# Performance work log

Hardware: AMD Instinct MI355X
Metric: run time of the kernel (lower is better)

Reference implementation:

```python
import jax, jax.numpy as jnp
from jax import lax

D_MODEL = 1024
BATCH = 8
SEQ = 2048
DEPTH = 2
DEC_BATCH = 128
DEC_SEQ = 1
PAST_LEN = 16384

N_MIXERS = 4
D_MIX = D_MODEL
D_GROUP = D_MIX // N_MIXERS
D_IN_PROJ = 8 * D_GROUP
GMLP_HEADS = 4
GMLP_HEAD_DIM = D_GROUP // GMLP_HEADS
CHUNK = 128
CONF_WIDTH = 31
SC_WIDTH = 3
POOL_WINDOWS = (2, 4, 8, 16)
POOL_GROUPS = len(POOL_WINDOWS)
POOL_GROUP_DIM = D_GROUP // POOL_GROUPS
POOL_BUF = max(POOL_WINDOWS) - 1
MEM_LEN = 256
XATTN_HEADS = 4
XATTN_HEAD_DIM = D_MODEL // XATTN_HEADS
D_FF = 4 * D_MODEL
EPS = 1e-6


def rms_norm(x, g):
    xf = x.astype(jnp.float32)
    y = xf * lax.rsqrt(jnp.mean(xf * xf, axis=-1, keepdims=True) + EPS)
    return (y * g.astype(jnp.float32)).astype(x.dtype)


def layer_norm(x, g, b):
    xf = x.astype(jnp.float32)
    xc = xf - jnp.mean(xf, axis=-1, keepdims=True)
    y = xc * lax.rsqrt(jnp.mean(xc * xc, axis=-1, keepdims=True) + EPS)
    return (y * g.astype(jnp.float32) + b.astype(jnp.float32)).astype(x.dtype)


def causal_depthwise_conv(buf, x, w):
    xx = jnp.concatenate([buf.astype(x.dtype), x], axis=1)
    out = lax.conv_general_dilated(xx, w[:, None, :].astype(x.dtype), window_strides=(1,), padding='VALID',
                                   dimension_numbers=('NWC', 'WIO', 'NWC'), feature_group_count=x.shape[-1])
    return out, xx[:, -(w.shape[0] - 1):]


def chunk_spatial_gate(v, ws, bs):
    bsz, t, c = v.shape
    n_chunks = -(-t // CHUNK)
    vp = jnp.pad(v, ((0, 0), (0, n_chunks * CHUNK - t), (0, 0)))
    vp = vp.reshape(bsz, n_chunks, CHUNK, GMLP_HEADS, GMLP_HEAD_DIM)
    mask = jnp.tril(jnp.ones((CHUNK, CHUNK), dtype=bool))
    wsm = jnp.where(mask[None], ws, jnp.zeros_like(ws)).astype(v.dtype)
    z = jnp.einsum('hts,bcshd->bcthd', wsm, vp) + bs.T.astype(v.dtype)[None, None, :, :, None]
    return z.reshape(bsz, n_chunks * CHUNK, c)[:, :t]


def multiscale_pool(buf, x, pos0, w_pool, scale):
    bsz, t, c = x.shape
    xx = jnp.concatenate([buf.astype(x.dtype), x], axis=1)
    cs = jnp.cumsum(xx.astype(jnp.float32), axis=1)
    cs = jnp.concatenate([jnp.zeros((bsz, 1, c), jnp.float32), cs], axis=1)
    ends = cs[:, POOL_BUF + 1:POOL_BUF + 1 + t]
    pos = pos0 + jnp.arange(t, dtype=jnp.int32)
    outs = []
    for g, w in enumerate(POOL_WINDOWS):
        lo, hi = g * POOL_GROUP_DIM, (g + 1) * POOL_GROUP_DIM
        starts = cs[:, POOL_BUF + 1 - w:POOL_BUF + 1 - w + t, lo:hi]
        cnt = jnp.minimum(w, pos + 1).astype(jnp.float32)[None, :, None]
        outs.append((ends[..., lo:hi] - starts) / cnt)
    pooled = (jnp.concatenate(outs, axis=-1) - x.astype(jnp.float32)).astype(x.dtype)
    pooled = pooled.reshape(bsz, t, POOL_GROUPS, POOL_GROUP_DIM)
    y = jnp.einsum('btgc,gcd->btgd', pooled, w_pool).reshape(bsz, t, c) * scale
    return y, xx[:, -POOL_BUF:]


def token_mixers(h, buf_glu, buf_short, buf_pool, pos0, w_in, gmlp_ln_g, gmlp_ln_b, gmlp_ws, gmlp_bs,
                 conf_dw, conf_dw_b, conf_ln_g, conf_ln_b, sc_dw, pool_w, pool_scale, mix_out_g, w_out):
    bsz, t, _ = h.shape
    z = h @ w_in
    u, v, glu_a, glu_g, sc_b, sc_c, sc_x, pool_x = jnp.split(z, 8, axis=-1)
    vn = layer_norm(v, gmlp_ln_g, gmlp_ln_b)
    y_a = u * chunk_spatial_gate(vn, gmlp_ws, gmlp_bs)
    glu = glu_a * jax.nn.sigmoid(glu_g)
    conv_b, new_glu = causal_depthwise_conv(buf_glu, glu, conf_dw)
    y_b = jax.nn.silu(layer_norm(conv_b + conf_dw_b, conf_ln_g, conf_ln_b))
    conv_c, new_short = causal_depthwise_conv(buf_short, sc_c * sc_x, sc_dw)
    y_c = sc_b * conv_c
    y_d, new_pool = multiscale_pool(buf_pool, pool_x, pos0, pool_w, pool_scale)
    y = jnp.stack([y_a, y_b, y_c, y_d], axis=2)
    y = rms_norm(y, mix_out_g.reshape(N_MIXERS, D_GROUP)).reshape(bsz, t, D_MIX)
    return y @ w_out, vn, new_glu, new_short, new_pool


def mem_kv(mem, g_mem, w_k, w_v):
    bsz = mem.shape[0]
    m = rms_norm(mem, g_mem)
    k = (m @ w_k).reshape(bsz, MEM_LEN, XATTN_HEADS, XATTN_HEAD_DIM)
    v = (m @ w_v).reshape(bsz, MEM_LEN, XATTN_HEADS, XATTN_HEAD_DIM)
    return k, v


def cross_attend(h, k, v, w_q, w_o):
    bsz, t, _ = h.shape
    q = (h @ w_q).reshape(bsz, t, XATTN_HEADS, XATTN_HEAD_DIM)
    s = jnp.einsum('bthd,bmhd->bhtm', q, k.astype(h.dtype)).astype(jnp.float32) * (XATTN_HEAD_DIM ** -0.5)
    p = jax.nn.softmax(s, axis=-1).astype(h.dtype)
    o = jnp.einsum('bhtm,bmhd->bthd', p, v.astype(h.dtype)).reshape(bsz, t, XATTN_HEADS * XATTN_HEAD_DIM)
    return o @ w_o


def sq_relu_mlp(h, w1, w2):
    a = jax.nn.relu(h @ w1)
    return (a * a) @ w2


def nrm(k, shape, scale):
    return jax.random.normal(k, shape, jnp.float32) * scale


def gain(k, shape):
    return 1.0 + 0.02 * jax.random.normal(k, shape, jnp.float32)


def setup_inputs(seed: int = 0) -> dict:
    key = jax.random.key(seed)
    ks = jax.random.split(key, 33)
    hd = XATTN_HEADS * XATTN_HEAD_DIM
    return {
        'x_prompt': nrm(ks[0], (BATCH, SEQ, D_MODEL), 1.0),
        'x_sample': nrm(ks[1], (DEC_BATCH, DEC_SEQ, D_MODEL), 1.0),
        'mem_prompt': nrm(ks[2], (BATCH, MEM_LEN, D_MODEL), 1.0),
        'cache_mem_k': nrm(ks[3], (DEPTH, DEC_BATCH, MEM_LEN, XATTN_HEADS, XATTN_HEAD_DIM), 1.0),
        'cache_mem_v': nrm(ks[4], (DEPTH, DEC_BATCH, MEM_LEN, XATTN_HEADS, XATTN_HEAD_DIM), 1.0),
        'state_conv_glu': nrm(ks[5], (DEPTH, DEC_BATCH, CONF_WIDTH - 1, D_GROUP), 0.5),
        'state_conv_short': nrm(ks[6], (DEPTH, DEC_BATCH, SC_WIDTH - 1, D_GROUP), 0.5),
        'state_pool': nrm(ks[7], (DEPTH, DEC_BATCH, POOL_BUF, D_GROUP), 1.0),
        'norm_mix': gain(ks[8], (DEPTH, D_MODEL)),
        'w_in': nrm(ks[9], (DEPTH, D_MODEL, D_IN_PROJ), D_MODEL ** -0.5),
        'gmlp_ln_g': gain(ks[10], (DEPTH, D_GROUP)),
        'gmlp_ln_b': nrm(ks[11], (DEPTH, D_GROUP), 0.02),
        'gmlp_ws': nrm(ks[12], (DEPTH, GMLP_HEADS, CHUNK, CHUNK), 0.5 * CHUNK ** -0.5),
        'gmlp_bs': gain(ks[13], (DEPTH, GMLP_HEADS, CHUNK)),
        'conf_dw': nrm(ks[14], (DEPTH, CONF_WIDTH, D_GROUP), CONF_WIDTH ** -0.5),
        'conf_dw_b': nrm(ks[15], (DEPTH, D_GROUP), 0.02),
        'conf_ln_g': gain(ks[16], (DEPTH, D_GROUP)),
        'conf_ln_b': nrm(ks[17], (DEPTH, D_GROUP), 0.02),
        'sc_dw': nrm(ks[18], (DEPTH, SC_WIDTH, D_GROUP), SC_WIDTH ** -0.5),
        'pool_w': nrm(ks[19], (DEPTH, POOL_GROUPS, POOL_GROUP_DIM, POOL_GROUP_DIM), POOL_GROUP_DIM ** -0.5),
        'pool_scale': gain(ks[20], (DEPTH, D_GROUP)),
        'mix_out_g': gain(ks[21], (DEPTH, D_MIX)),
        'w_out': nrm(ks[22], (DEPTH, D_MIX, D_MODEL), D_MIX ** -0.5),
        'norm_xattn': gain(ks[23], (DEPTH, D_MODEL)),
        'norm_mem': gain(ks[24], (DEPTH, D_MODEL)),
        'w_xq': nrm(ks[25], (DEPTH, D_MODEL, hd), D_MODEL ** -0.5),
        'w_xk': nrm(ks[26], (DEPTH, D_MODEL, hd), D_MODEL ** -0.5),
        'w_xv': nrm(ks[27], (DEPTH, D_MODEL, hd), D_MODEL ** -0.5),
        'w_xo': nrm(ks[28], (DEPTH, hd, D_MODEL), hd ** -0.5),
        'norm_ffn': gain(ks[29], (DEPTH, D_MODEL)),
        'w_ff1': nrm(ks[30], (DEPTH, D_MODEL, D_FF), D_MODEL ** -0.5),
        'w_ff2': nrm(ks[31], (DEPTH, D_FF, D_MODEL), D_FF ** -0.5),
        'norm_final': gain(ks[32], (D_MODEL,)),
    }


def reference(x_prompt, x_sample, mem_prompt, cache_mem_k, cache_mem_v, state_conv_glu, state_conv_short,
              state_pool, norm_mix, w_in, gmlp_ln_g, gmlp_ln_b, gmlp_ws, gmlp_bs, conf_dw, conf_dw_b,
              conf_ln_g, conf_ln_b, sc_dw, pool_w, pool_scale, mix_out_g, w_out, norm_xattn, norm_mem,
              w_xq, w_xk, w_xv, w_xo, norm_ffn, w_ff1, w_ff2, norm_final):
    xp, xs = x_prompt, x_sample
    bp = xp.shape[0]
    mk_p, mv_p, glu_p, glu_s, sh_p, sh_s, pl_p, pl_s, v_s = [], [], [], [], [], [], [], [], []
    for l in range(DEPTH):
        mix_l = (w_in[l], gmlp_ln_g[l], gmlp_ln_b[l], gmlp_ws[l], gmlp_bs[l], conf_dw[l], conf_dw_b[l],
                 conf_ln_g[l], conf_ln_b[l], sc_dw[l], pool_w[l], pool_scale[l], mix_out_g[l], w_out[l])
        zb_glu = jnp.zeros((bp, CONF_WIDTH - 1, D_GROUP), xp.dtype)
        zb_sh = jnp.zeros((bp, SC_WIDTH - 1, D_GROUP), xp.dtype)
        zb_pl = jnp.zeros((bp, POOL_BUF, D_GROUP), xp.dtype)
        m_out, _, ng, nsh, npl = token_mixers(rms_norm(xp, norm_mix[l]), zb_glu, zb_sh, zb_pl, 0, *mix_l)
        xp = xp + m_out
        k_p, v_p = mem_kv(mem_prompt, norm_mem[l], w_xk[l], w_xv[l])
        xp = xp + cross_attend(rms_norm(xp, norm_xattn[l]), k_p, v_p, w_xq[l], w_xo[l])
        xp = xp + sq_relu_mlp(rms_norm(xp, norm_ffn[l]), w_ff1[l], w_ff2[l])
        mk_p.append(k_p); mv_p.append(v_p); glu_p.append(ng); sh_p.append(nsh); pl_p.append(npl)
        m_out, vn_s, ng, nsh, npl = token_mixers(rms_norm(xs, norm_mix[l]), state_conv_glu[l],
                                                 state_conv_short[l], state_pool[l], PAST_LEN, *mix_l)
        xs = xs + m_out
        xs = xs + cross_attend(rms_norm(xs, norm_xattn[l]), cache_mem_k[l], cache_mem_v[l], w_xq[l], w_xo[l])
        xs = xs + sq_relu_mlp(rms_norm(xs, norm_ffn[l]), w_ff1[l], w_ff2[l])
        glu_s.append(ng); sh_s.append(nsh); pl_s.append(npl); v_s.append(vn_s)
    y_prompt = rms_norm(xp, norm_final)
    y_sample = rms_norm(xs, norm_final)
    new_mem_k_prompt = jnp.stack(mk_p, axis=0)
    new_mem_v_prompt = jnp.stack(mv_p, axis=0)
    new_conv_glu_prompt = jnp.stack(glu_p, axis=0)
    new_conv_glu_sample = jnp.stack(glu_s, axis=0)
    new_conv_short_prompt = jnp.stack(sh_p, axis=0)
    new_conv_short_sample = jnp.stack(sh_s, axis=0)
    new_pool_prompt = jnp.stack(pl_p, axis=0)
    new_pool_sample = jnp.stack(pl_s, axis=0)
    new_gmlp_v_sample = jnp.stack(v_s, axis=0)
    return (y_prompt, y_sample, new_mem_k_prompt, new_mem_v_prompt, new_conv_glu_prompt, new_conv_glu_sample,
            new_conv_short_prompt, new_conv_short_sample, new_pool_prompt, new_pool_sample, new_gmlp_v_sample)
```

## Files before the change

### kernel.hip

```cpp
#define DUPMASK 0
#include <hip/hip_runtime.h>
#include <hip/hip_cooperative_groups.h>
#include <cstdio>
#include <cstdint>
namespace cg = cooperative_groups;
namespace pg8 {
#define PG8_LAS __attribute__((address_space(3)))
typedef unsigned short bf16_t;
typedef short bf16x8 __attribute__((ext_vector_type(8)));
typedef float f32x4 __attribute__((ext_vector_type(4)));
typedef unsigned u32x4 __attribute__((ext_vector_type(4)));
constexpr int BM = 256, BK = 64, HALF = 128, HTB = HALF * BK * 2  , STAGE_BYTES = 8 * HTB, NXCD = 8, WGM = 8;

__host__ __device__ __forceinline__ int lds_byte(int r, int c) { const int st = (r >> 4) * 2 + (c >> 5), rr = r & 15, cc = c & 31, ob = rr * 64 + cc * 2; return st * 1024 + (ob ^ (((ob >> 9) & 1) << 5)); }
__host__ __device__ __forceinline__ void stage_rc(int b, int& R, int& C) { const int st = b / 1024, sb = b % 1024, swz = sb ^ (((sb >> 9) & 1) << 5); R = (st >> 1) * 16 + swz / 64; C = (st & 1) * 32 + (swz % 64) / 2; }
__host__ __device__ __forceinline__ int perm32(int rho) { const int n = rho >> 4, i = rho & 15; return 8 * (i >> 2) + 4 * n + (i & 3); }

struct Unit { int pm, pn; };
struct Gemm { const bf16_t* A; const bf16_t* Bt; int M, N, K; };

struct StaticOrder {
    int nM, nN, nwg, G, c;
    __host__ __device__ void init(int M, int N, int G_, int c_) { nM = M / BM; nN = N / BM; nwg = nM * nN; G = G_; c = c_; }
    __host__ __device__ bool next(int i, Unit& u) const {
// ... 338 lines not shown
    const f32x4* xr = (const f32x4*)xrow + lane; float s = 0.f;
#pragma unroll
    for (int j = 0; j < 4; ++j) { const f32x4 v = xr[64 * j]; s += hsq4(v); st_bf4(orow + 4 * lane + 256 * j, v); }
    return wave_sum(s);
}

struct Args { const float* in[N_IN]; float* out; unsigned char* ws; int ph_lo, ph_hi; };
typedef const __attribute__((address_space(4))) Args* AP;

DI void prologue(AP a, LAS unsigned char* lds, int wave, int lane) {
    unsigned char* ws = a->ws;
    LAS float* scr = (LAS float*)(lds + wave * 16384);
    const int gw = blockIdx.x * NWAVES + wave, NGW = gridDim.x * NWAVES;
    constexpr int IT_IN = 16 * 64, IT_SQ = 16 * 32, IT_F1 = 16 * 128, IT_F2 = 64 * 32, IT_L = IT_IN + 5 * IT_SQ + IT_F1 + IT_F2;
    for (int it = gw; it < NL * IT_L; it += NGW) {
        const int l = it / IT_L; int r = it % IT_L;
        unsigned char* wl = ws + WS_W + (size_t)l * W_LSTRIDE;
        if (r < IT_IN) { p0_transpose_item(a->in[I_WIN] + (size_t)l * DM * DIN, a->in[I_NMIX] + l * DM, DM, DIN, (bf16_t*)(wl + W_IN), 0, scr, r, lane); continue; } r -= IT_IN;
        if (r < IT_SQ) { p0_transpose_item(a->in[I_WOUT] + (size_t)l * DM * DM, nullptr, DM, DM, (bf16_t*)(wl + W_OUT), 0, scr, r, lane); continue; } r -= IT_SQ;
        if (r < IT_SQ) { p0_transpose_item(a->in[I_WQ] + (size_t)l * DM * DM, a->in[I_NXA] + l * DM, DM, DM, (bf16_t*)(wl + W_Q), 0, scr, r, lane); continue; } r -= IT_SQ;
        if (r < IT_SQ) { p0_transpose_item(a->in[I_WK] + (size_t)l * DM * DM, a->in[I_NMEM] + l * DM, DM, DM, (bf16_t*)(ws + WS_WKV), l * 2048, scr, r, lane); continue; } r -= IT_SQ;
        if (r < IT_SQ) { p0_transpose_item(a->in[I_WV] + (size_t)l * DM * DM, a->in[I_NMEM] + l * DM, DM, DM, (bf16_t*)(ws + WS_WKV), l * 2048 + 1024, scr, r, lane); continue; } r -= IT_SQ;
        if (r < IT_SQ) { p0_transpose_item(a->in[I_WO] + (size_t)l * DM * DM, nullptr, DM, DM, (bf16_t*)(wl + W_O), 0, scr, r, lane); continue; } r -= IT_SQ;
        if (r < IT_F1) { p0_transpose_item(a->in[I_WF1] + (size_t)l * DM * DFF, a->in[I_NFF] + l * DM, DM, DFF, (bf16_t*)(wl + W_F1), 0, scr, r, lane); continue; } r -= IT_F1;
        p0_transpose_item(a->in[I_WF2] + (size_t)l * DFF * DM, nullptr, DFF, DM, (bf16_t*)(wl + W_F2), 0, scr, r, lane);
    }
    {
        bf16_t* XB = (bf16_t*)(ws + WS_XB); float* SS = (float*)(ws + WS_SS);
        for (int m = gw; m < MP; m += NGW) { const float s = row_to_bf16(a->in[I_XP] + (size_t)m * DM, XB + (size_t)m * DM, lane); if (lane < 16) SS[(size_t)m * 16 + lane] = lane == 0 ? s : 0.f; }
        bf16_t* MB = (bf16_t*)(ws + WS_MEMB); float* MS = (float*)(ws + WS_MEMSS);
        for (int m = gw; m < MM; m += NGW) { const float s = row_to_bf16(a->in[I_MEM] + (size_t)m * DM, MB + (size_t)m * DM, lane); if (lane == 0) MS[m] = s; }
    }
    {
        const int gt = blockIdx.x * NTHR + wave * 64 + lane, NGT = gridDim.x * NTHR;
        for (int i = gt; i < NL * 4 * 128 * 128; i += NGT) { const int l = i >> 16, r = i & 65535, t = (r >> 7) & 127, s = r & 127;
            ((bf16_t*)(ws + WS_W + (size_t)l * W_LSTRIDE + W_GWS))[r] = (bf16_t)(pk2(s <= t ? a->in[I_GWS][i] : 0.f, 0.f) & 0xffffu); }
        for (int i = gt; i < NL * 4 * 64 * 64; i += NGT) { const int l = i >> 14, r = i & 16383, g = r >> 12, d = (r >> 6) & 63, c = r & 63;
            ((bf16_t*)(ws + WS_W + (size_t)l * W_LSTRIDE + W_PWT))[r] = (bf16_t)(pk2(a->in[I_PW][(size_t)l * 16384 + g * 4096 + c * 64 + d], 0.f) & 0xffffu); }
        for (int i = gt; i < NS * DM / 4; i += NGT) ((f32x4*)(ws + WS_XS))[i] = ((const f32x4*)a->in[I_XS])[i];
        for (int i = gt; i < (int)((WS_END - WS_ZS) / 16); i += NGT) ((f32x4*)(ws + WS_ZS))[i] = (f32x4){0.f, 0.f, 0.f, 0.f};
        for (int i = gt; i < NL * 3 * NS; i += NGT) ((float*)(ws + WS_SSQ))[i] = 0.f;
    }
}

#ifndef MIXP
#define MIXP 15
#endif
constexpr int VNT_P = 136;
constexpr int TT_OFF = 69632, TT_P = 260;
constexpr int CW_OFF = 96256;
constexpr int PL_P = 264;

DI void tt_rows_out(LAS unsigned char* lds, bf16_t* Yrow0, const float* mog, int wave, int lane) {
    const LAS float* TT = (const LAS float*)(lds + TT_OFF);
    const f32x4 g = *(const f32x4*)(mog + 4 * lane);
#pragma unroll
    for (int i = 0; i < 8; ++i) {
        const int tt = 8 * wave + i;
        const f32x4 v = *(const LAS f32x4*)(TT + tt * TT_P + 4 * lane);
        const float r = rsqrtf(wave_sum(hsq4(v)) * (1.0f / DG) + EPS);
        st_bf4(Yrow0 + (size_t)tt * DM + 4 * lane, v * r * g);
    }
}

DI void mixer_unit(AP a, int l, int uidx, LAS unsigned char* lds, int wave, int lane) {
    unsigned char* ws = a->ws;
    const int b = uidx >> 5, ju = uidx & 31, t0 = ju * 64, off = t0 & 127, tc = t0 - off;
    const size_t R0 = (size_t)b * SEQ + t0;
    const bf16_t* Z = (const bf16_t*)(ws + WS_Z);
    bf16_t* Y = (bf16_t*)(ws + WS_Y);
    const float* mog = a->in[I_MOG] + l * DM;
    if (MIXP & 1) {
        int lq_ = lane; asm volatile("" : "+v"(lq_)); const int lane = lq_; const int fr = lane & 15, fq = lane >> 4; (void)fr; (void)fq;
        LAS bf16_t* VNT = (LAS bf16_t*)lds;
        const f32x4 lg = *(const f32x4*)(a->in[I_LNG] + l * DG + 4 * lane), lb = *(const f32x4*)(a->in[I_LNB] + l * DG + 4 * lane);
        const int nrow = off + 64;
        for (int s = wave; s < nrow; s += NWAVES) {
            const f32x4 v = ld_bf4(Z + ((size_t)b * SEQ + tc + s) * DIN + 256 + 4 * lane);
            const float mean = wave_sum(hsum4(v)) * (1.0f / DG); const f32x4 d = v - mean;
            const float rstd = rsqrtf(wave_sum(hsq4(d)) * (1.0f / DG) + EPS);
            const f32x4 vn = d * rstd * lg + lb;
#pragma unroll
            for (int i = 0; i < 4; ++i) VNT[(4 * lane + i) * VNT_P + s] = (bf16_t)(pk2(vn[i], 0.f) & 0xffffu);
        }
        __syncthreads();
        const int mt = wave & 3, hp = wave >> 2, tl0 = off + 16 * mt, nks = (tl0 + 16 + 31) >> 5;
        const bf16_t* GW = (const bf16_t*)(ws + WS_W + (size_t)l * W_LSTRIDE + W_GWS);
        LAS float* TT = (LAS float*)(lds + TT_OFF);
#pragma unroll
        for (int hh = 0; hh < 2; ++hh) {
            const int h = 2 * hp + hh;
            f32x4 acc[4];
#pragma unroll
            for (int dt = 0; dt < 4; ++dt) acc[dt] = (f32x4){0.f, 0.f, 0.f, 0.f};
            for (int ks = 0; ks < nks; ++ks) {
                const bf16x8 af = *(const bf16x8*)(GW + ((size_t)h * 128 + tl0 + fr) * 128 + 32 * ks + 8 * fq);
#pragma unroll
                for (int dt = 0; dt < 4; ++dt) {
                    const bf16x8 bfr = *(const LAS bf16x8*)(VNT + (h * 64 + dt * 16 + fr) * VNT_P + 32 * ks + 8 * fq);
                    acc[dt] = __builtin_amdgcn_mfma_f32_16x16x32_bf16(af, bfr, acc[dt], 0, 0, 0);
                }
            }
#pragma unroll
            for (int dt = 0; dt < 4; ++dt)
#pragma unroll
                for (int j = 0; j < 4; ++j) {
                    const int tl = 16 * mt + 4 * fq + j, d = h * 64 + dt * 16 + fr;
                    const float bs = a->in[I_GBS][(l * 4 + h) * 128 + off + tl];
                    const float uu = bf2f(Z[(R0 + tl) * DIN + d]);
                    TT[tl * TT_P + d] = uu * (acc[dt][j] + bs);
                }
        }
        __syncthreads();
        tt_rows_out(lds, Y + R0 * DM + 0 * DG, mog + 0 * DG, wave, lane);
        __syncthreads();
    }
    if (MIXP & 2) {
        int lq_ = lane; asm volatile("" : "+v"(lq_)); const int lane = lq_; const int fr = lane & 15, fq = lane >> 4; (void)fr; (void)fq;
        LAS float* G = (LAS float*)lds; LAS float* CW = (LAS float*)(lds + CW_OFF);
        for (int rr = wave; rr < 94; rr += NWAVES) {
            const int t = t0 - 30 + rr; f32x4 gl = {0.f, 0.f, 0.f, 0.f};
            if (t >= 0) { const bf16_t* zr = Z + ((size_t)b * SEQ + t) * DIN; const f32x4 ga = ld_bf4(zr + 512 + 4 * lane), gg = ld_bf4(zr + 768 + 4 * lane);
#pragma unroll
                for (int i = 0; i < 4; ++i) gl[i] = ga[i] * sigmoidf_(gg[i]); }
            *(LAS f32x4*)(G + rr * 256 + 4 * lane) = gl;
            if (ju == 31 && rr >= 64) *(f32x4*)(a->out + O_GLUP + ((size_t)(l * NB + b) * 30 + (rr - 64)) * DG + 4 * lane) = gl;
        }
        for (int i = wave * 64 + lane; i < 31 * 64; i += NTHR) ((LAS f32x4*)CW)[i] = ((const f32x4*)(a->in[I_CDW] + (size_t)l * 31 * DG))[i];
        __syncthreads();
        f32x4 acc[8];
#pragma unroll
        for (int i = 0; i < 8; ++i) acc[i] = (f32x4){0.f, 0.f, 0.f, 0.f};
        f32x4 wj[8];
#pragma unroll
        for (int i = 0; i < 38; ++i) {
            const f32x4 g = *(const LAS f32x4*)(G + (8 * wave + i) * 256 + 4 * lane);
            if (i <= 30) wj[i & 7] = *(const LAS f32x4*)(CW + i * 256 + 4 * lane);
#pragma unroll
            for (int tt = 0; tt < 8; ++tt) { const int j = i - tt; if (j >= 0 && j <= 30) acc[tt] += wj[j & 7] * g; }
            if (i & 1) asm volatile("" ::: "memory");
        }
        const f32x4 cb = *(const f32x4*)(a->in[I_CDWB] + l * DG + 4 * lane), lg = *(const f32x4*)(a->in[I_CLNG] + l * DG + 4 * lane), lb = *(const f32x4*)(a->in[I_CLNB] + l * DG + 4 * lane);
        const f32x4 mg = *(const f32x4*)(mog + 1 * DG + 4 * lane);
#pragma unroll
        for (int tt = 0; tt < 8; ++tt) {
            const f32x4 x = acc[tt] + cb;
            const float mean = wave_sum(hsum4(x)) * (1.0f / DG); const f32x4 d = x - mean;
            const float rstd = rsqrtf(wave_sum(hsq4(d)) * (1.0f / DG) + EPS);
            f32x4 y = d * rstd * lg + lb;
#pragma unroll
            for (int i = 0; i < 4; ++i) y[i] = y[i] * sigmoidf_(y[i]);
            const float r = rsqrtf(wave_sum(hsq4(y)) * (1.0f / DG) + EPS);
            st_bf4(Y + (R0 + 8 * wave + tt) * DM + 1 * DG + 4 * lane, y * r * mg);
        }
        __syncthreads();
    }
    asm volatile("" ::: "memory");
    if (MIXP & 4) {
        int lq_ = lane; asm volatile("" : "+v"(lq_)); const int lane = lq_; const int fr = lane & 15, fq = lane >> 4; (void)fr; (void)fq;
        const float* sw = a->in[I_SCDW] + (size_t)l * 3 * DG;
        const f32x4 w0 = *(const f32x4*)(sw + 4 * lane), w1 = *(const f32x4*)(sw + DG + 4 * lane), w2 = *(const f32x4*)(sw + 2 * DG + 4 * lane);
        const f32x4 mg = *(const f32x4*)(mog + 2 * DG + 4 * lane);
        f32x4 s[10];
#pragma unroll
        for (int i = 0; i < 10; ++i) {
            const int t = t0 + 8 * wave - 2 + i; s[i] = (f32x4){0.f, 0.f, 0.f, 0.f};
            if (t >= 0) { const bf16_t* zr = Z + ((size_t)b * SEQ + t) * DIN; s[i] = ld_bf4(zr + 1280 + 4 * lane) * ld_bf4(zr + 1536 + 4 * lane); }
        }
#pragma unroll
        for (int tt = 0; tt < 8; ++tt) {
            const int tl = 8 * wave + tt;
            const f32x4 sb = ld_bf4(Z + (R0 + tl) * DIN + 1024 + 4 * lane);
            const f32x4 y = sb * (w0 * s[tt] + w1 * s[tt + 1] + w2 * s[tt + 2]);
            const float r = rsqrtf(wave_sum(hsq4(y)) * (1.0f / DG) + EPS);
            st_bf4(Y + (R0 + tl) * DM + 2 * DG + 4 * lane, y * r * mg);
            if (ju == 31 && tl >= 62) *(f32x4*)(a->out + O_SHP + ((size_t)(l * NB + b) * 2 + (tl - 62)) * DG + 4 * lane) = s[tt + 2];
        }
    }
    asm volatile("s_waitcnt vmcnt(0)" ::: "memory");
    if (MIXP & 8) {
        int lq_ = lane; asm volatile("" : "+v"(lq_)); const int lane = lq_; const int fr = lane & 15, fq = lane >> 4; (void)fr; (void)fq;
        LAS bf16_t* PL = (LAS bf16_t*)lds; LAS float* TT = (LAS float*)(lds + TT_OFF);
        const int g = lane >> 4, w = 2 << g;
        f32x4 px[23];
#pragma unroll
        for (int i = 0; i < 23; ++i) {
            const int t = t0 + 8 * wave - 15 + i; px[i] = (f32x4){0.f, 0.f, 0.f, 0.f};
            if (t >= 0) px[i] = ld_bf4(Z + ((size_t)b * SEQ + t) * DIN + 1792 + 4 * lane);
        }
#pragma unroll
        for (int tt = 0; tt < 8; ++tt) {
            const int tl = 8 * wave + tt, t = t0 + tl;
            f32x4 sum = {0.f, 0.f, 0.f, 0.f};
#pragma unroll
            for (int i = 0; i < 16; ++i) if (i < w) sum += px[15 + tt - i];
            const float cnt = (float)min(w, t + 1);
            const f32x4 pooled = sum / cnt - px[15 + tt];
            u32x2 pw; pw.x = pk2(pooled.x, pooled.y); pw.y = pk2(pooled.z, pooled.w);
            *(LAS u32x2*)(PL + tl * PL_P + 4 * lane) = pw;
            if (ju == 31 && tl >= 49) *(f32x4*)(a->out + O_PLP + ((size_t)(l * NB + b) * 15 + (tl - 49)) * DG + 4 * lane) = px[15 + tt];
        }
        __syncthreads();
        const int mt = wave & 3, gp = wave >> 2;
        const bf16_t* PWT = (const bf16_t*)(ws + WS_W + (size_t)l * W_LSTRIDE + W_PWT);
#pragma unroll
        for (int gg = 0; gg < 2; ++gg) {
            const int gi = 2 * gp + gg;
#pragma unroll
            for (int nt = 0; nt < 4; ++nt) {
                f32x4 acc = {0.f, 0.f, 0.f, 0.f};
#pragma unroll
                for (int ks = 0; ks < 2; ++ks) {
                    const bf16x8 af = *(const LAS bf16x8*)(PL + (16 * mt + fr) * PL_P + gi * 64 + 32 * ks + 8 * fq);
                    const bf16x8 bfr = *(const bf16x8*)(PWT + ((size_t)gi * 64 + 16 * nt + fr) * 64 + 32 * ks + 8 * fq);
                    acc = __builtin_amdgcn_mfma_f32_16x16x32_bf16(af, bfr, acc, 0, 0, 0);
                }
                const int d = gi * 64 + 16 * nt + fr; const float sc = a->in[I_PSC][l * DG + d];
#pragma unroll
                for (int j = 0; j < 4; ++j) TT[(16 * mt + 4 * fq + j) * TT_P + d] = acc[j] * sc;
            }
        }
        __syncthreads();
        tt_rows_out(lds, Y + R0 * DM + 3 * DG, mog + 3 * DG, wave, lane);
        __syncthreads();
    }
}

DI void mixer_sample(AP a, int l, int bs, LAS unsigned char* lds, int wave, int lane) {
    unsigned char* ws = a->ws;
    const float* z = (const float*)(ws + WS_ZS) + ((size_t)l * NS + bs) * DIN;
    const float zrs = rsqrtf(((const float*)(ws + WS_SSQ))[(l * 3 + 0) * NS + bs] * (1.0f / DM) + EPS);
    float* ys = (float*)(ws + WS_YS) + (size_t)bs * DM;
    const float* mog = a->in[I_MOG] + l * DM;
    const int c4 = 4 * lane;
    {
        const f32x4 u = *(const f32x4*)(z + c4) * zrs, v = *(const f32x4*)(z + 256 + c4) * zrs;
        const f32x4 lg = *(const f32x4*)(a->in[I_LNG] + l * DG + c4), lb = *(const f32x4*)(a->in[I_LNB] + l * DG + c4);
        const float mean = wave_sum(hsum4(v)) * (1.0f / DG); const f32x4 d = v - mean;
        const float rstd = rsqrtf(wave_sum(hsq4(d)) * (1.0f / DG) + EPS);
        const f32x4 vn = d * rstd * lg + lb;
        *(f32x4*)(a->out + O_GV + ((size_t)l * NS + bs) * DG + c4) = vn;
        const int h = lane >> 4;
        const float w00 = a->in[I_GWS][((size_t)(l * 4 + h) * 128) * 128], b0 = a->in[I_GBS][(l * 4 + h) * 128];
        const f32x4 y = u * (vn * w00 + b0);
        const float r = rsqrtf(wave_sum(hsq4(y)) * (1.0f / DG) + EPS);
        *(f32x4*)(ys + c4) = y * r * *(const f32x4*)(mog + c4);
    }
    {
        const f32x4 ga = *(const f32x4*)(z + 512 + c4) * zrs, gg = *(const f32x4*)(z + 768 + c4) * zrs;
        f32x4 glu;
#pragma unroll
        for (int i = 0; i < 4; ++i) glu[i] = ga[i] * sigmoidf_(gg[i]);
        const float* st = a->in[I_SGLU] + ((size_t)(l * NS + bs) * 30) * DG + c4;
        float* so = a->out + O_GLUS + ((size_t)(l * NS + bs) * 30) * DG + c4;
        const float* cw = a->in[I_CDW] + (size_t)l * 31 * DG + c4;
        f32x4 acc = *(const f32x4*)(cw + 30 * DG) * glu;
#pragma unroll 6
        for (int j = 0; j < 30; ++j) { const f32x4 sv = *(const f32x4*)(st + j * DG); acc += *(const f32x4*)(cw + j * DG) * sv; if (j >= 1) *(f32x4*)(so + (j - 1) * DG) = sv; }
        *(f32x4*)(so + 29 * DG) = glu;
        const f32x4 x = acc + *(const f32x4*)(a->in[I_CDWB] + l * DG + c4);
        const float mean = wave_sum(hsum4(x)) * (1.0f / DG); const f32x4 d = x - mean;
        const float rstd = rsqrtf(wave_sum(hsq4(d)) * (1.0f / DG) + EPS);
        f32x4 y = d * rstd * *(const f32x4*)(a->in[I_CLNG] + l * DG + c4) + *(const f32x4*)(a->in[I_CLNB] + l * DG + c4);
#pragma unroll
        for (int i = 0; i < 4; ++i) y[i] = y[i] * sigmoidf_(y[i]);
        const float r = rsqrtf(wave_sum(hsq4(y)) * (1.0f / DG) + EPS);
        *(f32x4*)(ys + DG + c4) = y * r * *(const f32x4*)(mog + DG + c4);
    }
    {
        const f32x4 sb = *(const f32x4*)(z + 1024 + c4) * zrs, s = (*(const f32x4*)(z + 1280 + c4) * zrs) * (*(const f32x4*)(z + 1536 + c4) * zrs);
        const float* st = a->in[I_SSH] + ((size_t)(l * NS + bs) * 2) * DG + c4;
        float* so = a->out + O_SHS + ((size_t)(l * NS + bs) * 2) * DG + c4;
        const float* sw = a->in[I_SCDW] + (size_t)l * 3 * DG + c4;
        const f32x4 s0 = *(const f32x4*)st, s1 = *(const f32x4*)(st + DG);
        const f32x4 y = sb * (*(const f32x4*)sw * s0 + *(const f32x4*)(sw + DG) * s1 + *(const f32x4*)(sw + 2 * DG) * s);
        *(f32x4*)so = s1; *(f32x4*)(so + DG) = s;
        const float r = rsqrtf(wave_sum(hsq4(y)) * (1.0f / DG) + EPS);
        *(f32x4*)(ys + 2 * DG + c4) = y * r * *(const f32x4*)(mog + 2 * DG + c4);
    }
    {
        const f32x4 px = *(const f32x4*)(z + 1792 + c4) * zrs;
        const float* st = a->in[I_SPL] + ((size_t)(l * NS + bs) * 15) * DG + c4;
        float* so = a->out + O_PLS + ((size_t)(l * NS + bs) * 15) * DG + c4;
        const int g = lane >> 4, w = 2 << g;
        f32x4 sum = px;
#pragma unroll
        for (int j = 0; j < 15; ++j) { const f32x4 sv = *(const f32x4*)(st + j * DG); if (15 - j < w) sum += sv; if (j >= 1) *(f32x4*)(so + (j - 1) * DG) = sv; }
        *(f32x4*)(so + 14 * DG) = px;
        const f32x4 pooled = sum / (float)w - px;
        LAS float* PLs = (LAS float*)(lds + wave * 1024);
        *(LAS f32x4*)(PLs + c4) = pooled;
        asm volatile("s_waitcnt lgkmcnt(0)" ::: "memory");
        const float* pw = a->in[I_PW] + (size_t)l * 16384 + (size_t)g * 4096 + 4 * (lane & 15);
        f32x4 acc = {0.f, 0.f, 0.f, 0.f};
#pragma unroll 8
        for (int c = 0; c < 64; ++c) acc += *(const f32x4*)(pw + c * 64) * PLs[g * 64 + c];
        const f32x4 y = acc * *(const f32x4*)(a->in[I_PSC] + l * DG + c4);
        const float r = rsqrtf(wave_sum(hsq4(y)) * (1.0f / DG) + EPS);
        *(f32x4*)(ys + 3 * DG + c4) = y * r * *(const f32x4*)(mog + 3 * DG + c4);
        asm volatile("s_waitcnt lgkmcnt(0)" ::: "memory");
    }
}

DI void attn_unit(AP a, int l, int uidx, int wave, int lane) {
    unsigned char* ws = a->ws;
    const int b = uidx >> 5, h = (uidx >> 3) & 3, qt = uidx & 7;
    const int r32 = lane & 31, hi = lane >> 5;
    const size_t q0 = (size_t)b * SEQ + qt * 256 + 32 * wave;
    const bf16_t* Qp = (const bf16_t*)(ws + WS_Q) + (q0 + r32) * DM + h * 256 + 8 * hi;
    const bf16_t* Kp = (const bf16_t*)(ws + WS_KP) + ((size_t)l * MM + b * 256 + r32) * DM + h * 256 + 8 * hi;
    const bf16_t* Vp = (const bf16_t*)(ws + WS_VT) + ((size_t)((l * NB + b) * 4 + h) * 256 + r32) * 256 + 4 * hi;
    bf16x8 qf[16];
#pragma unroll
    for (int ks = 0; ks < 16; ++ks) qf[ks] = *(const bf16x8*)(Qp + 16 * ks);
    f32x16 S[8];
#pragma unroll
    for (int kt = 0; kt < 8; ++kt) {
#pragma unroll
        for (int i = 0; i < 16; ++i) S[kt][i] = 0.f;
#pragma unroll
        for (int ks = 0; ks < 16; ++ks) {
            const bf16x8 kf = *(const bf16x8*)(Kp + (size_t)kt * 32 * DM + 16 * ks);
            S[kt] = __builtin_amdgcn_mfma_f32_32x32x16_bf16(kf, qf[ks], S[kt], 0, 0, 0);
        }
    }
    float mx = -3.0e38f;
#pragma unroll
    for (int kt = 0; kt < 8; ++kt)
#pragma unroll
        for (int i = 0; i < 16; ++i) mx = fmaxf(mx, S[kt][i]);
    mx = fmaxf(mx, __shfl_xor(mx, 32));
    float sum = 0.f; const float mxl = mx * 1.4426950408889634f;
#pragma unroll
    for (int kt = 0; kt < 8; ++kt)
#pragma unroll
        for (int i = 0; i < 16; ++i) { const float p = exp2f(S[kt][i] * 1.4426950408889634f - mxl); S[kt][i] = p; sum += p; }
    sum += __shfl_xor(sum, 32);
    const float inv = 1.0f / sum;
    bf16x8 pf[16];
#pragma unroll
    for (int kt = 0; kt < 8; ++kt)
#pragma unroll
        for (int c = 0; c < 2; ++c) {
            u32x4 p; p.x = pk2(S[kt][8 * c + 0], S[kt][8 * c + 1]); p.y = pk2(S[kt][8 * c + 2], S[kt][8 * c + 3]); p.z = pk2(S[kt][8 * c + 4], S[kt][8 * c + 5]); p.w = pk2(S[kt][8 * c + 6], S[kt][8 * c + 7]);
            pf[2 * kt + c] = __builtin_bit_cast(bf16x8, p);
        }
    bf16_t* Op = (bf16_t*)(ws + WS_O) + (q0 + r32) * DM + h * 256 + 4 * hi;
#pragma unroll
    for (int dt = 0; dt < 8; ++dt) {
        f32x16 o;
#pragma unroll
        for (int i = 0; i < 16; ++i) o[i] = 0.f;
#pragma unroll
        for (int kc = 0; kc < 16; ++kc) {
            const bf16_t* vp = Vp + (size_t)dt * 32 * 256 + 16 * kc;
            const u32x2 v0 = *(const u32x2*)vp, v1 = *(const u32x2*)(vp + 8);
            u32x4 vv; vv.x = v0.x; vv.y = v0.y; vv.z = v1.x; vv.w = v1.y;
            o = __builtin_amdgcn_mfma_f32_32x32x16_bf16(__builtin_bit_cast(bf16x8, vv), pf[kc], o, 0, 0, 0);
        }
#pragma unroll
        for (int rg = 0; rg < 4; ++rg) {
            u32x2 w; w.x = pk2(o[4 * rg] * inv, o[4 * rg + 1] * inv); w.y = pk2(o[4 * rg + 2] * inv, o[4 * rg + 3] * inv);
            *(u32x2*)(Op + 32 * dt + 8 * rg) = w;
        }
    }
}

DI void attn_sample_unit(AP a, int l, int uidx, LAS unsigned char* lds, int wave, int lane) {
    unsigned char* ws = a->ws;
    const int bs = uidx >> 1, hp = uidx & 1;
    LAS float* SC = (LAS float*)lds;
    LAS float* RED = (LAS float*)(lds + 4096);
    const float* qp = (const float*)(ws + WS_QS) + ((size_t)l * NS + bs) * DM + hp * 512 + 8 * lane;
    const float qrs = 0.0625f * rsqrtf(((const float*)(ws + WS_SSQ))[(l * 3 + 1) * NS + bs] * (1.0f / DM) + EPS);
    const f32x4 q0 = *(const f32x4*)qp * qrs, q1 = *(const f32x4*)(qp + 4) * qrs;
    const float* Kb = a->in[I_CK] + ((size_t)(l * NS + bs) * MEM) * DM + hp * 512 + 8 * lane;
    const float* Vb = a->in[I_CV] + ((size_t)(l * NS + bs) * MEM) * DM + hp * 512 + 8 * lane;
#pragma unroll 8
    for (int mi = 0; mi < 32; ++mi) {
        const int m = wave + 8 * mi;
        const f32x4 k0 = *(const f32x4*)(Kb + (size_t)m * DM), k1 = *(const f32x4*)(Kb + (size_t)m * DM + 4);
        float d = hsum4(k0 * q0) + hsum4(k1 * q1);
        d += __shfl_xor(d, 1); d += __shfl_xor(d, 2); d += __shfl_xor(d, 4); d += __shfl_xor(d, 8); d += __shfl_xor(d, 16);
        if ((lane & 31) == 0) SC[(lane >> 5) * 256 + m] = d;
    }
    __syncthreads();
    if (wave < 2) {
        const f32x4 v = *(const LAS f32x4*)(SC + wave * 256 + 4 * lane);
        float mx = fmaxf(fmaxf(v.x, v.y), fmaxf(v.z, v.w));
#pragma unroll
        for (int o = 1; o < 64; o <<= 1) mx = fmaxf(mx, __shfl_xor(mx, o));
        f32x4 e; e.x = __expf(v.x - mx); e.y = __expf(v.y - mx); e.z = __expf(v.z - mx); e.w = __expf(v.w - mx);
        const float inv = 1.0f / wave_sum(hsum4(e));
        *(LAS f32x4*)(SC + wave * 256 + 4 * lane) = e * inv;
    }
    __syncthreads();
    f32x4 o0 = {0.f, 0.f, 0.f, 0.f}, o1 = {0.f, 0.f, 0.f, 0.f};
#pragma unroll 8
    for (int mi = 0; mi < 32; ++mi) {
        const int m = wave + 8 * mi;
        const f32x4 v0 = *(const f32x4*)(Vb + (size_t)m * DM), v1 = *(const f32x4*)(Vb + (size_t)m * DM + 4);
        const float p = SC[(lane >> 5) * 256 + m];
        o0 += v0 * p; o1 += v1 * p;
    }
    *(LAS f32x4*)(RED + wave * 512 + 8 * lane) = o0; *(LAS f32x4*)(RED + wave * 512 + 8 * lane + 4) = o1;
    __syncthreads();
    {
        const int t = wave * 64 + lane; float s = 0.f;
#pragma unroll
        for (int w = 0; w < 8; ++w) s += RED[w * 512 + t];
        ((float*)(ws + WS_OS))[(size_t)bs * DM + hp * 512 + t] = s;
    }
    __syncthreads();
}


#define XB_TMO      128
#define XB_XCNT(j)  (256  + 64 * (j))
#define XB_XSUB(j)  (1280 + 64 * (j))
#define XB_XGEN(j)  (2304 + 64 * (j))
#define XB_TOP      3328
#define XB_TOPGEN   3392
#define XCD_BAR_WORDS 3456
#define XB_SPIN_CAP (1u << 18)
DI unsigned xb_ld(unsigned* p)              { return __hip_atomic_load(p, __ATOMIC_RELAXED, __HIP_MEMORY_SCOPE_AGENT); }
DI unsigned xb_add(unsigned* p, unsigned v) { return __hip_atomic_fetch_add(p, v, __ATOMIC_RELAXED, __HIP_MEMORY_SCOPE_AGENT); }
DI unsigned xb_xcc_id() { return (unsigned)__builtin_amdgcn_s_getreg((3 << 11) | 20) & 0xFu; }
#define XB_SPIN(cond, bar) do { unsigned _sp = 0; while (cond) { __builtin_amdgcn_s_sleep(1); \
    if ((++_sp & 255u) == 0u) { if (xb_ld(&(bar)[XB_TMO])) break; if (_sp > XB_SPIN_CAP) { atomicAdd(&(bar)[XB_TMO], 1u); break; } } } } while (0)
struct XcdBarrier { unsigned* bar; unsigned x; volatile LAS unsigned* st; };
DI XcdBarrier xcd_barrier_post(unsigned* bar, volatile LAS unsigned* st) {
    XcdBarrier b; b.bar = bar; b.x = xb_xcc_id(); b.st = st;
    if (threadIdx.x == 0) (void)xb_add(&bar[XB_XCNT(b.x)], 1u);
    return b;
}
DI void xcd_barrier_complete(unsigned* bar, unsigned x, unsigned& nloc, unsigned& nx) {
    const unsigned G = gridDim.x * gridDim.y * gridDim.z;
    unsigned sum, cnt, mine, sp = 0u;
    for (;;) {
        sum = 0u; cnt = 0u; mine = 0u;
#pragma unroll
        for (unsigned j = 0; j < 16; ++j) { const unsigned c = xb_ld(&bar[XB_XCNT(j)]); sum += c; cnt += (c > 0u) ? 1u : 0u; mine = (j == x) ? c : mine; }
        if (sum == G) break;
        __builtin_amdgcn_s_sleep(1);
        if ((++sp & 255u) == 0u) { if (xb_ld(&bar[XB_TMO])) break; if (sp > XB_SPIN_CAP) { atomicAdd(&bar[XB_TMO], 1u); break; } }
    }
    nloc = mine > 0u ? mine : 1u; nx = cnt > 0u ? cnt : 1u;
}
DI void xcd_barrier(const XcdBarrier& b) {
    asm volatile("s_waitcnt vmcnt(0)" ::: "memory");
    __syncthreads();
    if (threadIdx.x == 0) {
        unsigned* bar = b.bar;
        __builtin_amdgcn_s_waitcnt(0);
        unsigned nloc = b.st[0], nx = b.st[1];
        if (nloc == 0u) { xcd_barrier_complete(bar, b.x, nloc, nx); b.st[0] = nloc; b.st[1] = nx; }
        const unsigned old = xb_add(&bar[XB_XSUB(b.x)], 1u);
        const unsigned gen = old / nloc;
        if (old + 1u == (gen + 1u) * nloc) {
            __builtin_amdgcn_fence(__ATOMIC_RELEASE, "agent");
            asm volatile("s_waitcnt vmcnt(0)" ::: "memory");
            const unsigned og = xb_add(&bar[XB_TOP], 1u);
            const unsigned tg = og / nx;
            if (og + 1u == (tg + 1u) * nx) xb_add(&bar[XB_TOPGEN], 1u);
            else XB_SPIN(xb_ld(&bar[XB_TOPGEN]) == tg, bar);
            __builtin_amdgcn_fence(__ATOMIC_ACQUIRE, "agent");
            xb_add(&bar[XB_XGEN(b.x)], 1u);
            asm volatile("s_waitcnt vmcnt(0)" ::: "memory");
        } else {
            XB_SPIN(xb_ld(&bar[XB_XGEN(b.x)]) == gen, bar);
            __builtin_amdgcn_fence(__ATOMIC_ACQUIRE, "agent");
            asm volatile("s_waitcnt vmcnt(0)" ::: "memory");
        }
    }
    __syncthreads();
}

#ifndef PMASK
#define PMASK 0xffff
#endif
#ifndef DUPMASK
#define DUPMASK 0
#endif
constexpr int N_PHASES = 18;
__global__ void __launch_bounds__(NTHR, 2) fwd_kernel(Args a_) {
    extern __shared__ __attribute__((aligned(16))) unsigned char lds_raw[];
    LAS unsigned char* lds = (LAS unsigned char*)lds_raw;
    cg::grid_group grid = cg::this_grid();
    volatile LAS unsigned* MISC = (volatile LAS unsigned*)(lds + LDS_BYTES - 256);
    if (threadIdx.x < 32) MISC[threadIdx.x] = 0u;
    __syncthreads();
    const XcdBarrier xbar = xcd_barrier_post((unsigned*)(a_.ws + WS_CTL), MISC + 8);
    const int ph_lo = a_.ph_lo, ph_hi = a_.ph_hi;
    for (int ph = ph_lo; ph < ph_hi; ++ph) {
        AP a = (AP)__builtin_amdgcn_kernarg_segment_ptr();
        asm volatile("" : "+s"(a));
        int tid = threadIdx.x; asm volatile("" : "+v"(tid));
        const int lane = tid & 63, wave = __builtin_amdgcn_readfirstlane(tid >> 6);
        int bx = blockIdx.x; asm volatile("" : "+s"(bx));
        const int G = gridDim.x;
        unsigned char* ws = a->ws;
        bf16_t* XB = (bf16_t*)(ws + WS_XB); float* SS = (float*)(ws + WS_SS); float* XF = a->out + O_YP;
        float* XS = (float*)(ws + WS_XS); float* YS = (float*)(ws + WS_YS); float* OS = (float*)(ws + WS_OS);
        if (ph == 0) {
            for (int rep = 0; rep < ((DUPMASK & 64) ? 2 : 1); ++rep) prologue(a, lds, wave, lane);
        } else if (ph == N_PHASES - 1) { if (PMASK & 2) {
            const int gw = bx * NWAVES + wave, NGW = G * NWAVES;
            const float* gf = a->in[I_NFIN];
            for (int m = gw; m < MP + NS; m += NGW) {
                if (m < MP) {
                    const float rs = row_rs(SS + (size_t)m * 16); f32x4* yr = (f32x4*)(XF + (size_t)m * DM) + lane; const bf16_t* xr = XB + (size_t)m * DM + 4 * lane;
#pragma unroll
                    for (int j = 0; j < 4; ++j) yr[64 * j] = ld_bf4(xr + 256 * j) * rs * ((const f32x4*)gf)[lane + 64 * j];
                } else {
                    const int s = m - MP; const f32x4* xr = (const f32x4*)(XS + (size_t)s * DM) + lane; f32x4 v[4]; float sq = 0.f;
#pragma unroll
                    for (int j = 0; j < 4; ++j) { v[j] = xr[64 * j]; sq += hsq4(v[j]); }
                    const float rs = rsqrtf(wave_sum(sq) * (1.0f / DM) + EPS);
                    f32x4* yo = (f32x4*)(a->out + O_YS + (size_t)s * DM) + lane;
#pragma unroll
                    for (int j = 0; j < 4; ++j) yo[64 * j] = v[j] * rs * ((const f32x4*)gf)[lane + 64 * j];
                }
            }
        } } else {
            const int l = (ph - 1) >> 3, sub = (ph - 1) & 7;
            unsigned char* wl = ws + WS_W + (size_t)l * W_LSTRIDE;
            pg8::StaticOrder S;
            if (sub == 0) { if (PMASK & 4) {
                { pg8::Gemm g{XB, (const bf16_t*)(wl + W_IN), MP, DIN, DM}; S.init(MP, DIN, G, bx);
                  EpiScale<0> E{(bf16_t*)(ws + WS_Z), DIN, SS};
                  for (int rep = 0; rep < ((DUPMASK & 256) ? 2 : 1); ++rep) pg8::gemm_phase<EpiScale<0>, pg8::StaticOrder, true, true>(lds, g, S, E); }
                if (l == 0) { pg8::Gemm g{(const bf16_t*)(ws + WS_MEMB), (const bf16_t*)(ws + WS_WKV), MM, 4096, DM}; S.init(MM, 4096, G, bx);
                  EpiKV E{(const float*)(ws + WS_MEMSS), a->out + O_MK, a->out + O_MV, (bf16_t*)(ws + WS_KP), (bf16_t*)(ws + WS_VT)};
                  pg8::gemm_phase<EpiKV, pg8::StaticOrder, true, true>(lds, g, S, E); }
                sgemm_phase_p<0, true, 2>(XS, DM, (const bf16_t*)(wl + W_IN), DIN, (float*)(ws + WS_ZS) + (size_t)l * NS * DIN, nullptr, (float*)(ws + WS_SSQ) + (l * 3 + 0) * NS, ws, bx, G, wave, lane);
            } } else if (sub == 1) {
                for (int rep = 0; rep < ((DUPMASK & 4) ? 2 : 1); ++rep) for (int u = bx; u < 256; u += G) mixer_unit(a, l, u, lds, wave, lane);
                { const int gwr = (G - 1 - bx) * NWAVES + wave; if ((PMASK & 16) && gwr < NS) mixer_sample(a, l, gwr, lds, wave, lane); }
            } else if (sub == 2 || sub == 5 || sub == 7) { if (PMASK & 32) {
                const bf16_t* A = (const bf16_t*)(ws + (sub == 2 ? WS_Y : sub == 5 ? WS_O : WS_H));
                const bf16_t* Bt = (const bf16_t*)(wl + (sub == 2 ? W_OUT : sub == 5 ? W_O : W_F2));
                const int K = sub == 7 ? DFF : DM;
                pg8::Gemm g{A, Bt, MP, DM, K}; S.init(MP, DM, G, bx);
                EpiRes E{XB, SS};
                pg8::gemm_phase<EpiRes, pg8::StaticOrder, true, true>(lds, g, S, E);

                if (sub == 7) sgemm_phase_p<1, false, 2>((const float*)(ws + WS_HS) + (size_t)l * NS * DFF, DFF, Bt, DM, XS, (const float*)(ws + WS_SSQ) + (l * 3 + 2) * NS, nullptr, ws, bx, G, wave, lane);
                else sgemm_phase_p<0, false, 1>(sub == 2 ? YS : OS, DM, Bt, DM, XS, nullptr, nullptr, ws, bx, G, wave, lane);
            } } else if (sub == 3) { if (PMASK & 64) {
                pg8::Gemm g{XB, (const bf16_t*)(wl + W_Q), MP, DM, DM}; S.init(MP, DM, G, bx);
                EpiScale<1> E{(bf16_t*)(ws + WS_Q), DM, SS};
                for (int rep = 0; rep < ((DUPMASK & 512) ? 2 : 1); ++rep) pg8::gemm_phase<EpiScale<1>, pg8::StaticOrder, true, true>(lds, g, S, E);
                sgemm_phase_p<0, true, 1>(XS, DM, (const bf16_t*)(wl + W_Q), DM, (float*)(ws + WS_QS) + (size_t)l * NS * DM, nullptr, (float*)(ws + WS_SSQ) + (l * 3 + 1) * NS, ws, bx, G, wave, lane);
            } } else if (sub == 4) {
                for (int rep = 0; rep < ((DUPMASK & 1) ? 2 : 1); ++rep) for (int u = bx; u < 256; u += G) attn_unit(a, l, u, wave, lane);
                for (int rep = 0; rep < ((DUPMASK & 2) ? 2 : 1); ++rep) for (int u = bx; u < 256; u += G) attn_sample_unit(a, l, u, lds, wave, lane);
            } else { if (PMASK & 512) {
                pg8::Gemm g{XB, (const bf16_t*)(wl + W_F1), MP, DFF, DM}; S.init(MP, DFF, G, bx);
                EpiScale<2> E{(bf16_t*)(ws + WS_H), DFF, SS};
                for (int rep = 0; rep < ((DUPMASK & 32) ? 2 : 1); ++rep) pg8::gemm_phase<EpiScale<2>, pg8::StaticOrder, true, true>(lds, g, S, E);
                sgemm_phase_p<0, true, 4>(XS, DM, (const bf16_t*)(wl + W_F1), DFF, (float*)(ws + WS_HS) + (size_t)l * NS * DFF, nullptr, (float*)(ws + WS_SSQ) + (l * 3 + 2) * NS, ws, bx, G, wave, lane);
            } }
        }
        if (ph + 1 < ph_hi) { if (ph >= N_PHASES) grid.sync();   else { xcd_barrier(xbar); if (DUPMASK & 16) xcd_barrier(xbar); } }
    }
}

#ifndef N_LAUNCH_MODE
#define N_LAUNCH_MODE 1
#endif
extern "C" void kernel_launch(void* const* d_in, const int* in_sizes, int n_in, void* d_out, int out_size, void* d_ws, size_t ws_size, hipStream_t stream) {
    static int grid = 0;
    if (grid == 0) {
        if (n_in != N_IN || (size_t)out_size != O_END || ws_size < WS_END + 106 * MiB) { fprintf(stderr, "kernel_launch: unexpected sizes n_in %d out %d ws %zu\n", n_in, out_size, ws_size); grid = -1; return; }
        int dev = 0, cus = 0, per_cu = 0;
        if (hipGetDevice(&dev) != hipSuccess || hipDeviceGetAttribute(&cus, hipDeviceAttributeMultiprocessorCount, dev) != hipSuccess) { grid = -1; return; }
        if (hipFuncSetAttribute((const void*)fwd_kernel, hipFuncAttributeMaxDynamicSharedMemorySize, LDS_BYTES) != hipSuccess) { fprintf(stderr, "kernel_launch: hipFuncSetAttribute failed\n"); grid = -1; return; }
        if (hipOccupancyMaxActiveBlocksPerMultiprocessor(&per_cu, (const void*)fwd_kernel, NTHR, LDS_BYTES) != hipSuccess || per_cu < 1) { fprintf(stderr, "kernel_launch: occupancy query says %d\n", per_cu); per_cu = 1; }
        (void)hipGetLastError();
        grid = cus;
    }
    if (grid < 0) return;
    if (hipMemsetAsync((char*)d_ws + WS_CTL, 0, CTL_ZERO_BYTES, stream) != hipSuccess) { fprintf(stderr, "kernel_launch: memset failed\n"); return; }
    Args a{};
    for (int i = 0; i < N_IN; ++i) a.in[i] = (const float*)d_in[i];
    a.out = (float*)d_out; a.ws = (unsigned char*)d_ws;
#if N_LAUNCH_MODE == 1
    a.ph_lo = 0; a.ph_hi = N_PHASES;
    void* args[] = {&a};
    hipError_t e = hipLaunchCooperativeKernel((const void*)fwd_kernel, dim3(grid), dim3(NTHR), args, LDS_BYTES, stream);
    if (e != hipSuccess) fprintf(stderr, "cooperative launch failed: %s (grid %d)\n", hipGetErrorString(e), grid);
#else
    for (int ph = 0; ph < N_PHASES; ++ph) {
        a.ph_lo = ph; a.ph_hi = ph + 1;
        hipLaunchKernelGGL(fwd_kernel, dim3(grid), dim3(NTHR), LDS_BYTES, stream, a);
    }
#endif
}
```

Baseline: 1.767 ms.

## Stage cross-attention K and V tiles in LDS shared across waves

```diff
diff --git a/kernel.hip b/kernel.hip
--- a/kernel.hip
+++ b/kernel.hip
@@ -664,17 +664,27 @@
     }
 }
 
-DI void attn_unit(AP a, int l, int uidx, int wave, int lane) {
+constexpr int KVP = 264;
+DI void attn_unit(AP a, int l, int uidx, LAS unsigned char* lds, int wave, int lane) {
     unsigned char* ws = a->ws;
     const int b = uidx >> 5, h = (uidx >> 3) & 3, qt = uidx & 7;
-    const int r32 = lane & 31, hi = lane >> 5;
+    const int r32 = lane & 31, hi = lane >> 5, tid = wave * 64 + lane;
+    LAS bf16_t* KV = (LAS bf16_t*)lds;
     const size_t q0 = (size_t)b * SEQ + qt * 256 + 32 * wave;
     const bf16_t* Qp = (const bf16_t*)(ws + WS_Q) + (q0 + r32) * DM + h * 256 + 8 * hi;
-    const bf16_t* Kp = (const bf16_t*)(ws + WS_KP) + ((size_t)l * MM + b * 256 + r32) * DM + h * 256 + 8 * hi;
-    const bf16_t* Vp = (const bf16_t*)(ws + WS_VT) + ((size_t)((l * NB + b) * 4 + h) * 256 + r32) * 256 + 4 * hi;
+    const bf16_t* Kg = (const bf16_t*)(ws + WS_KP) + ((size_t)l * MM + b * 256) * DM + h * 256;
+    const bf16_t* Vg = (const bf16_t*)(ws + WS_VT) + ((size_t)((l * NB + b) * 4 + h) * 256) * 256;
+    const bf16_t* kgl = Kg + (size_t)(tid >> 5) * DM + (tid & 31) * 8; const bf16_t* vgl = Vg + (size_t)(tid >> 5) * 256 + (tid & 31) * 8;
+    LAS bf16_t* kvl = KV + (tid >> 5) * KVP + (tid & 31) * 8;
     bf16x8 qf[16];
 #pragma unroll
     for (int ks = 0; ks < 16; ++ks) qf[ks] = *(const bf16x8*)(Qp + 16 * ks);
+    u32x4 st[16];
+#pragma unroll
+    for (int i = 0; i < 16; ++i) st[i] = *(const u32x4*)(kgl + i * 16 * DM);
+#pragma unroll
+    for (int i = 0; i < 16; ++i) *(LAS u32x4*)(kvl + i * 16 * KVP) = st[i];
+    __syncthreads();
     f32x16 S[8];
 #pragma unroll
     for (int kt = 0; kt < 8; ++kt) {
@@ -682,10 +692,13 @@
         for (int i = 0; i < 16; ++i) S[kt][i] = 0.f;
 #pragma unroll
         for (int ks = 0; ks < 16; ++ks) {
-            const bf16x8 kf = *(const bf16x8*)(Kp + (size_t)kt * 32 * DM + 16 * ks);
+            const bf16x8 kf = *(const LAS bf16x8*)(KV + (kt * 32 + r32) * KVP + 16 * ks + 8 * hi);
             S[kt] = __builtin_amdgcn_mfma_f32_32x32x16_bf16(kf, qf[ks], S[kt], 0, 0, 0);
         }
     }
+    asm volatile("" ::: "memory");
+#pragma unroll
+    for (int i = 0; i < 8; ++i) st[i] = *(const u32x4*)(vgl + i * 16 * 256);
     float mx = -3.0e38f;
 #pragma unroll
     for (int kt = 0; kt < 8; ++kt)
@@ -693,30 +706,41 @@
         for (int i = 0; i < 16; ++i) mx = fmaxf(mx, S[kt][i]);
     mx = fmaxf(mx, __shfl_xor(mx, 32));
     float sum = 0.f; const float mxl = mx * 1.4426950408889634f;
-#pragma unroll
-    for (int kt = 0; kt < 8; ++kt)
+    bf16x8 pf[16];
+#pragma unroll
+    for (int kt = 0; kt < 8; ++kt) {
 #pragma unroll
         for (int i = 0; i < 16; ++i) { const float p = exp2f(S[kt][i] * 1.4426950408889634f - mxl); S[kt][i] = p; sum += p; }
-    sum += __shfl_xor(sum, 32);
-    const float inv = 1.0f / sum;
-    bf16x8 pf[16];
-#pragma unroll
-    for (int kt = 0; kt < 8; ++kt)
 #pragma unroll
         for (int c = 0; c < 2; ++c) {
             u32x4 p; p.x = pk2(S[kt][8 * c + 0], S[kt][8 * c + 1]); p.y = pk2(S[kt][8 * c + 2], S[kt][8 * c + 3]); p.z = pk2(S[kt][8 * c + 4], S[kt][8 * c + 5]); p.w = pk2(S[kt][8 * c + 6], S[kt][8 * c + 7]);
             pf[2 * kt + c] = __builtin_bit_cast(bf16x8, p);
         }
+    }
+    sum += __shfl_xor(sum, 32);
+    const float inv = 1.0f / sum;
+    __syncthreads();
+#pragma unroll
+    for (int i = 0; i < 8; ++i) *(LAS u32x4*)(kvl + i * 16 * KVP) = st[i];
+    asm volatile("" ::: "memory");
+#pragma unroll
+    for (int i = 0; i < 8; ++i) st[i] = *(const u32x4*)(vgl + (i + 8) * 16 * 256);
+    __syncthreads();
     bf16_t* Op = (bf16_t*)(ws + WS_O) + (q0 + r32) * DM + h * 256 + 4 * hi;
 #pragma unroll
     for (int dt = 0; dt < 8; ++dt) {
+        if (dt == 4) {
+#pragma unroll
+            for (int i = 0; i < 8; ++i) *(LAS u32x4*)(kvl + (i + 8) * 16 * KVP) = st[i];
+            __syncthreads();
+        }
         f32x16 o;
 #pragma unroll
         for (int i = 0; i < 16; ++i) o[i] = 0.f;
 #pragma unroll
         for (int kc = 0; kc < 16; ++kc) {
-            const bf16_t* vp = Vp + (size_t)dt * 32 * 256 + 16 * kc;
-            const u32x2 v0 = *(const u32x2*)vp, v1 = *(const u32x2*)(vp + 8);
+            const LAS bf16_t* vp = KV + (dt * 32 + r32) * KVP + 16 * kc + 4 * hi;
+            const u32x2 v0 = *(const LAS u32x2*)vp, v1 = *(const LAS u32x2*)(vp + 8);
             u32x4 vv; vv.x = v0.x; vv.y = v0.y; vv.z = v1.x; vv.w = v1.y;
             o = __builtin_amdgcn_mfma_f32_32x32x16_bf16(__builtin_bit_cast(bf16x8, vv), pf[kc], o, 0, 0, 0);
         }
@@ -726,6 +750,7 @@
             *(u32x2*)(Op + 32 * dt + 8 * rg) = w;
         }
     }
+    __syncthreads();
 }
 
 DI void attn_sample_unit(AP a, int l, int uidx, LAS unsigned char* lds, int wave, int lane) {
@@ -915,7 +940,7 @@
                 for (int rep = 0; rep < ((DUPMASK & 512) ? 2 : 1); ++rep) pg8::gemm_phase<EpiScale<1>, pg8::StaticOrder, true, true>(lds, g, S, E);
                 sgemm_phase_p<0, true, 1>(XS, DM, (const bf16_t*)(wl + W_Q), DM, (float*)(ws + WS_QS) + (size_t)l * NS * DM, nullptr, (float*)(ws + WS_SSQ) + (l * 3 + 1) * NS, ws, bx, G, wave, lane);
             } } else if (sub == 4) {
-                for (int rep = 0; rep < ((DUPMASK & 1) ? 2 : 1); ++rep) for (int u = bx; u < 256; u += G) attn_unit(a, l, u, wave, lane);
+                for (int rep = 0; rep < ((DUPMASK & 1) ? 2 : 1); ++rep) for (int u = bx; u < 256; u += G) attn_unit(a, l, u, lds, wave, lane);
                 for (int rep = 0; rep < ((DUPMASK & 2) ? 2 : 1); ++rep) for (int u = bx; u < 256; u += G) attn_sample_unit(a, l, u, lds, wave, lane);
             } else { if (PMASK & 512) {
                 pg8::Gemm g{XB, (const bf16_t*)(wl + W_F1), MP, DFF, DM}; S.init(MP, DFF, G, bx);
```

Result: faster. 1.609 ms (-8.9%).
